# Kernel optimization log

Measured on AMD Instinct MI355X. Metric: run time of the kernel, lower is better.

The kernel has to match this reference:

```python
import math
import jax, jax.numpy as jnp
from jax import lax

D_MODEL = 1024
BATCH = 32
SEQ = 256
DEPTH = 2
DEC_BATCH = 8
DEC_SEQ = 1024

F32 = jnp.float32
GRID_W = 64
POS_BASE = 10000.0
EPS = 1e-6
N_DIR = 2
D_MIX = D_MODEL
N_MIXERS = 4
GROUP_W = D_MIX // N_MIXERS
D_FF = -(-8 * D_MODEL // (3 * 256)) * 256

HY_W = GROUP_W
HY_IN = 3 * HY_W
HY_SHORT = 3
HY_BANDS = 16
HY_EMB = 1 + 2 * HY_BANDS
HY_HIDDEN = 64
HY_DECAY_TARGET = 1e-2
HY_FAST = 0.3
HY_SLOW = 1.5

SSD_HEADDIM = 64
SSD_INNER = GROUP_W
SSD_HEADS = SSD_INNER // SSD_HEADDIM
SSD_GROUPS = 2
SSD_STATE = 64
SSD_CONV = 4
SSD_CHUNK = 64
SSD_XBC = SSD_INNER + 2 * SSD_GROUPS * SSD_STATE
SSD_IN = SSD_INNER + SSD_XBC + N_DIR * SSD_HEADS

LRU_W = GROUP_W
LRU_HEADS = 4
LRU_HD = LRU_W // LRU_HEADS
LRU_CONV = 4
LRU_C = 8.0
LRU_IN = 2 * LRU_W

GDN_HEAD_DIM = 64
GDN_HEADS = GROUP_W // GDN_HEAD_DIM
GDN_CONV = 4
GDN_CHUNK = 64
GDN_IN = 4 * GROUP_W + 2 * N_DIR * GDN_HEADS

IN_W = HY_IN + SSD_IN + LRU_IN + GDN_IN
IN_SPLITS = (HY_IN, HY_IN + SSD_IN, HY_IN + SSD_IN + LRU_IN)


def rmsnorm(x, g):
    xf = x.astype(F32)
    y = xf * lax.rsqrt(jnp.mean(xf * xf, axis=-1, keepdims=True) + EPS)
    return (y * g).astype(x.dtype)


def l2norm(x):
    return x * lax.rsqrt(jnp.sum(x * x, axis=-1, keepdims=True) + EPS)


def dwconv(x, w):
    K = w.shape[0]
    L = x.shape[1]
    left = K // 2
    xp = jnp.pad(x, ((0, 0), (left, K - 1 - left), (0, 0)))
    return sum(xp[:, j:j + L] * w[j] for j in range(K))


def grid_pos_embed(n_tokens):
    rows = n_tokens // GRID_W
    rr, cc = jnp.meshgrid(jnp.arange(rows, dtype=F32), jnp.arange(GRID_W, dtype=F32), indexing='ij')
    quarter = D_MODEL // 4
    omega = 1.0 / (POS_BASE ** (jnp.arange(quarter, dtype=F32) / quarter))
    def enc(pos):
        ang = pos.reshape(-1)[:, None] * omega[None, :]
        return jnp.concatenate([jnp.sin(ang), jnp.cos(ang)], axis=-1)
    return jnp.concatenate([enc(rr), enc(cc)], axis=-1)


def hyena_filters(L, p):
    t = jnp.linspace(0.0, 1.0, L, dtype=F32)[:, None]
    w = (2.0 * math.pi / L) * jnp.arange(L, dtype=F32)[:, None]
    bands = jnp.linspace(1e-4, HY_BANDS - 1, HY_BANDS, dtype=F32)[None, :]
    feats = jnp.concatenate([t, jnp.cos(bands * w), -jnp.sin(bands * w)], axis=-1)
    h = jnp.sin(p['hy_freq'][0] * (feats @ p['hy_w1'] + p['hy_b1']))
    h = jnp.sin(p['hy_freq'][1] * (h @ p['hy_w2'] + p['hy_b2']))
    h = (h @ p['hy_w3']).reshape(L, N_DIR, HY_W).astype(F32)
    max_decay = math.log(HY_DECAY_TARGET) / HY_FAST
    min_decay = math.log(HY_DECAY_TARGET) / HY_SLOW
    deltas = jnp.abs(jnp.linspace(min_decay, max_decay, HY_W, dtype=F32))
    h = h * jnp.exp(-t * deltas)[:, None, :]
    return h / jnp.sum(jnp.abs(h), axis=(0, 1), keepdims=True)


def hyena_mixer(u, p):
    L = u.shape[1]
    x0, x1, v = jnp.split(dwconv(u, p['hy_conv']), 3, axis=-1)
    filt = hyena_filters(L, p)
    z = v * x1
    n = 2 * L
    def conv_fft(s, h):
        spec = jnp.fft.rfft(s, n=n, axis=1) * jnp.fft.rfft(h, n=n, axis=0)[None]
        return jnp.fft.irfft(spec, n=n, axis=1)[:, :L]
    y = conv_fft(z, filt[:, 0]) + conv_fft(z[:, ::-1], filt[:, 1])[:, ::-1] + z * p['hy_bias']
    return x0 * y


def segsum(a):
    T = a.shape[-1]
    cs = jnp.cumsum(a, axis=-1)
    diff = cs[..., :, None] - cs[..., None, :]
    return jnp.where(jnp.tril(jnp.ones((T, T), dtype=bool)), diff, -jnp.inf)


def ssd_scan(x, a, b, c, s0):
    bsz, L, H, P = x.shape
    N = b.shape[-1]
    nc = L // SSD_CHUNK
    x = x.reshape(bsz, nc, SSD_CHUNK, H, P)
    b = b.reshape(bsz, nc, SSD_CHUNK, H, N)
    c = c.reshape(bsz, nc, SSD_CHUNK, H, N)
    a = a.reshape(bsz, nc, SSD_CHUNK, H).transpose(0, 3, 1, 2)
    acs = jnp.cumsum(a, axis=-1)
    y_diag = jnp.einsum('bclhn,bcshn,bhcls,bcshp->bclhp', c, b, jnp.exp(segsum(a)), x)
    decay_in = jnp.exp(acs[..., -1:] - acs)
    chunk_states = jnp.einsum('bclhn,bhcl,bclhp->bchpn', b, decay_in, x)
    chunk_states = jnp.concatenate([s0[:, None], chunk_states], axis=1)
    chunk_decay = jnp.exp(segsum(jnp.pad(acs[..., -1], ((0, 0), (0, 0), (1, 0)))))
    states = jnp.einsum('bhzc,bchpn->bzhpn', chunk_decay, chunk_states)
    y_off = jnp.einsum('bclhn,bchpn,bhcl->bclhp', c, states[:, :-1], jnp.exp(acs))
    return (y_diag + y_off).reshape(bsz, L, H, P), states[:, -1]


def ssd_mixer(u, s0, p):
    bsz, L, _ = u.shape
    s0 = s0.astype(F32)
    z, xbc, dt_raw = jnp.split(u, [SSD_INNER, SSD_INNER + SSD_XBC], axis=-1)
    xbc = jax.nn.silu(dwconv(xbc, p['ssd_conv']))
    xs, bm, cm = jnp.split(xbc, [SSD_INNER, SSD_INNER + SSD_GROUPS * SSD_STATE], axis=-1)
    xs = xs.reshape(bsz, L, SSD_HEADS, SSD_HEADDIM)
    rep = SSD_HEADS // SSD_GROUPS
    bm = jnp.repeat(bm.reshape(bsz, L, SSD_GROUPS, SSD_STATE), rep, axis=2)
    cm = jnp.repeat(cm.reshape(bsz, L, SSD_GROUPS, SSD_STATE), rep, axis=2)
    dt = jax.nn.softplus(dt_raw.reshape(bsz, L, N_DIR, SSD_HEADS) + p['ssd_dt_bias'])
    a = -jnp.exp(p['ssd_a_log']) * dt
    xdt = xs[:, :, None] * dt[..., None]
    y_f, s_f = ssd_scan(xdt[:, :, 0], a[:, :, 0], bm, cm, s0[:, 0])
    y_b, s_b = ssd_scan(xdt[:, ::-1, 1], a[:, ::-1, 1], bm[:, ::-1], cm[:, ::-1], s0[:, 1])
    y = y_f + y_b[:, ::-1] + xs * p['ssd_d'][:, None]
    y = y.reshape(bsz, L, SSD_INNER) * jax.nn.silu(z)
    return rmsnorm(y, p['ssd_norm']), jnp.stack([s_f, s_b], axis=1)


def linear_scan(a, b, h0):
    b = b.at[:, 0].add(a[:, 0] * h0)
    def combine(left, right):
        return left[0] * right[0], right[0] * left[1] + right[1]
    return lax.associative_scan(combine, (a, b), axis=1)[1]


def rglru_mixer(u, s0, p):
    bsz, L, _ = u.shape
    s0 = s0.astype(F32)
    xr, gate = jnp.split(u, 2, axis=-1)
    xc = dwconv(xr, p['lru_conv'])
    xh = xc.reshape(bsz, L, LRU_HEADS, LRU_HD)
    r = jax.nn.sigmoid(jnp.einsum('blhi,dhij->bldhj', xh, p['lru_w_r']).reshape(bsz, L, N_DIR, LRU_W) + p['lru_b_r'])
    i = jax.nn.sigmoid(jnp.einsum('blhi,dhij->bldhj', xh, p['lru_w_i']).reshape(bsz, L, N_DIR, LRU_W) + p['lru_b_i'])
    log_a = -LRU_C * r * jax.nn.softplus(-p['lru_lambda'])
    a = jnp.exp(log_a)
    bterm = jnp.sqrt(-jnp.expm1(2.0 * log_a)) * i * xc[:, :, None]
    h_f = linear_scan(a[:, :, 0], bterm[:, :, 0], s0[:, 0])
    h_b = linear_scan(a[:, ::-1, 1], bterm[:, ::-1, 1], s0[:, 1])
    y = (h_f + h_b[:, ::-1]) * jax.nn.gelu(gate)
    return y, jnp.stack([h_f[:, -1], h_b[:, -1]], axis=1)


def gated_delta_chunked(q, k, v, g, beta, s0):
    bsz, H, L, _ = q.shape
    Dv = v.shape[-1]
    C = GDN_CHUNK
    nc = L // C
    q, k, v = (t.reshape(bsz, H, nc, C, -1) for t in (q, k, v))
    gc = jnp.cumsum(g.reshape(bsz, H, nc, C), axis=-1)
    beta = beta.reshape(bsz, H, nc, C, 1)
    incl = jnp.tril(jnp.ones((C, C), dtype=bool))
    strict = jnp.tril(jnp.ones((C, C), dtype=bool), k=-1)
    diff = gc[..., :, None] - gc[..., None, :]
    decay = jnp.where(incl, jnp.exp(jnp.where(incl, diff, 0.0)), 0.0)
    kb = k * beta
    a_mat = jnp.where(strict, jnp.einsum('bhncd,bhnsd->bhncs', kb, k) * decay, 0.0)
    rhs = jnp.concatenate([v * beta, kb * jnp.exp(gc)[..., None]], axis=-1)
    sol = lax.linalg.triangular_solve(a_mat + jnp.eye(C, dtype=a_mat.dtype), rhs,
                                      left_side=True, lower=True, unit_diagonal=True)
    u, w = sol[..., :Dv], sol[..., Dv:]
    attn = jnp.where(incl, jnp.einsum('bhncd,bhnsd->bhncs', q, k) * decay, 0.0)
    def step(s, inp):
        q_i, k_i, u_i, w_i, gc_i, attn_i = inp
        v_new = u_i - jnp.einsum('bhcd,bhde->bhce', w_i, s)
        o = (jnp.einsum('bhcd,bhde->bhce', q_i * jnp.exp(gc_i)[..., None], s)
             + jnp.einsum('bhcs,bhse->bhce', attn_i, v_new))
        g_last = gc_i[..., -1:]
        s = (s * jnp.exp(g_last)[..., None]
             + jnp.einsum('bhcd,bhce->bhde', k_i * jnp.exp(g_last - gc_i)[..., None], v_new))
        return s, o
    xs = tuple(jnp.moveaxis(t, 2, 0) for t in (q, k, u, w, gc, attn))
    s_final, o = lax.scan(step, s0, xs)
    return jnp.moveaxis(o, 0, 2).reshape(bsz, H, L, Dv), s_final


def gdn_mixer(u, s0, p):
    bsz, L, _ = u.shape
    s0 = s0.astype(F32)
    qkv, zg, b_raw, a_raw = jnp.split(u, [3 * GROUP_W, 4 * GROUP_W, 4 * GROUP_W + N_DIR * GDN_HEADS], axis=-1)
    q, k, v = jnp.split(jax.nn.silu(dwconv(qkv, p['gdn_conv'])), 3, axis=-1)
    heads = lambda t: t.reshape(bsz, L, GDN_HEADS, GDN_HEAD_DIM).transpose(0, 2, 1, 3)
    q = l2norm(heads(q)) * (GDN_HEAD_DIM ** -0.5)
    k = l2norm(heads(k))
    v = heads(v)
    beta = jax.nn.sigmoid(b_raw.reshape(bsz, L, N_DIR, GDN_HEADS)).transpose(0, 2, 3, 1)
    g = (-jnp.exp(p['gdn_a_log'])
         * jax.nn.softplus(a_raw.reshape(bsz, L, N_DIR, GDN_HEADS) + p['gdn_dt_bias'])).transpose(0, 2, 3, 1)
    o_f, s_f = gated_delta_chunked(q, k, v, g[:, 0], beta[:, 0], s0[:, 0])
# ... rest of the reference not shown
```

## Files before the change

### kernel.hip

```cpp
#include <hip/hip_runtime.h>
#include <hip/hip_cooperative_groups.h>
#include <cstdio>
#include <cstdint>
namespace cg = cooperative_groups;

typedef _Float16 h16;
typedef _Float16 half8 __attribute__((ext_vector_type(8)));
typedef _Float16 half4 __attribute__((ext_vector_type(4)));
typedef float f32x4 __attribute__((ext_vector_type(4)));
#define LAS __attribute__((address_space(3)))
#ifndef GDN_ON
#define GDN_ON 1
#endif
#ifndef LRU_ON
#define LRU_ON 1
#endif
#ifndef SSD_ON
#define SSD_ON 1
#endif
#ifndef HY_ON
#define HY_ON 1
#endif

__device__ __forceinline__ int otid() { int t = threadIdx.x; asm volatile("" : "+v"(t)); return t; }
__device__ __forceinline__ int obid() { int b = blockIdx.x; asm volatile("" : "+s"(b)); return b; }
constexpr int NTOK = 16384, DM = 1024, INW = 3096, INWP = 3328, DFF = 2816;
constexpr int PROJ_LD = 3096;
constexpr int XLD = 2048;
constexpr float EPSF = 1e-6f;
constexpr int C_HY = 0, C_SSD = 768, C_LRU = 1544, C_GDN = 2056;
constexpr size_t OUT_LRU = 16777216, OUT_SSD = OUT_LRU + 32768, OUT_GDN = OUT_SSD + 2097152;
constexpr size_t WS_CTL = 0;
constexpr size_t WS_NORM = 4096;
constexpr size_t WS_BAR = 8192;
constexpr size_t WS_MOD = 24576;
constexpr size_t WS_HRAW = WS_MOD + 2ull * 9 * 6144 * 4;
constexpr size_t HRAW_L = 1280ull * 512;
constexpr size_t WS_G = WS_HRAW + 2 * HRAW_L * 4;
constexpr size_t G_L = 2560ull * 256;
constexpr size_t GR_L = 256ull * 2560;
constexpr float HY_SC = 256.f;
constexpr size_t WS_WIN = WS_G + 2 * G_L * 4;
constexpr size_t WS_WOUT = WS_WIN + 2ull * INWP * 1024 * 2;
constexpr size_t WS_WGU = WS_WOUT + 2ull * 1024 * 1024 * 2;
constexpr size_t WS_WD = WS_WGU + 2ull * 5632 * 1024 * 2;
constexpr size_t WS_H = WS_WD + 2ull * 1024 * 2816 * 2;
constexpr size_t WS_PROJ = WS_H + (size_t)NTOK * 1024 * 2;
constexpr size_t WS_TMP = WS_PROJ + (size_t)NTOK * PROJ_LD * 2;
constexpr size_t TMP_SZ = 2ull * NTOK * 256;
constexpr size_t WS_Z = WS_TMP + 3 * TMP_SZ * 2;
constexpr size_t WS_Y = WS_Z + (size_t)NTOK * 256 * 2;
constexpr size_t WS_END = WS_Z + (size_t)NTOK * 256 * 4;

struct Params {
  const float* in[40];
  float* out;
  unsigned char* ws;
};

__device__ __forceinline__ float siluf(float x) { return x * __builtin_amdgcn_rcpf(1.f + __expf(-x)); }
__device__ __forceinline__ float sigmf(float x) { return __builtin_amdgcn_rcpf(1.f + __expf(-x)); }
__device__ __forceinline__ float softplusf(float x) { return x > 20.f ? x : log1pf(__expf(x)); }
__device__ __forceinline__ float geluf(float x) { float u = 0.7978845608028654f * (x + 0.044715f * x * x * x); return 0.5f * x * (1.f + tanhf(u)); }
template <int CTRL> __device__ __forceinline__ float dppf(float x) {
  return __int_as_float(__builtin_amdgcn_update_dpp(0, __float_as_int(x), CTRL, 0xf, 0xf, true));
}
__device__ __forceinline__ float red8(float x) {
  x += dppf<0xB1>(x); x += dppf<0x4E>(x); x += dppf<0x141>(x); return x;
}
__device__ __forceinline__ float wave_sum(float x) {
#pragma unroll
  for (int o = 32; o > 0; o >>= 1) x += __shfl_xor(x, o);
  return x;
}
__device__ __forceinline__ void seqinfo(int seq, int& L, int& tokbase, bool& lat, int& b) {
  if (seq < 32) { L = 256; tokbase = seq * 256; lat = false; b = seq; }
  else { L = 1024; tokbase = 8192 + (seq - 32) * 1024; lat = true; b = seq - 32; }
}
__device__ __forceinline__ int modrow(int tok) { return tok < 8192 ? 0 : 1 + ((tok - 8192) >> 10); }

constexpr int BM = 256, BK = 64, HALF = 128, HT = HALF * BK, NXCD = 8, WGM = 8;
__device__ __forceinline__ int lds_byte(int r, int c) {
  int st = (r >> 4) * 2 + (c >> 5), rr = r & 15, cc = c & 31, ob = rr * 64 + cc * 2;
  return st * 1024 + (ob ^ (((ob >> 9) & 1) << 5));
}
__device__ __forceinline__ void stage_rc(int b, int& R, int& C) {
  int st = b / 1024, sb = b % 1024, swz = sb ^ (((sb >> 9) & 1) << 5);
  R = (st >> 1) * 16 + swz / 64; C = (st & 1) * 32 + (swz % 64) / 2;
}

struct Epi {
  int mode; h16* O; float* X; const float* ga;
  __device__ __forceinline__ void operator()(const f32x4 (&acc)[2][2][4][2], int brow, int bcol, int wr, int wc, int fr, int fq) const {
    if (mode == 0) {
#pragma unroll
      for (int ai = 0; ai < 2; ++ai)
#pragma unroll
        for (int m = 0; m < 4; ++m) {
          const int row = brow + ai * HALF + wr * 64 + m * 16 + fr;
#pragma unroll
          for (int bj = 0; bj < 2; ++bj) {
            const int col = bcol + bj * HALF + wc * 32 + fq * 8;
            if (col < INW) {
              const f32x4 v0 = acc[ai][bj][m][0], v1 = acc[ai][bj][m][1];
              half8 o = {(h16)v0[0], (h16)v0[1], (h16)v0[2], (h16)v0[3], (h16)v1[0], (h16)v1[1], (h16)v1[2], (h16)v1[3]};
              *(half8*)(O + (size_t)row * PROJ_LD + col) = o;
            }
          }
        }
    } else if (mode == 1) {
      const float* g = ga + (size_t)modrow(brow) * 6144;
#pragma unroll
      for (int bj = 0; bj < 2; ++bj) {
        const int col = bcol + bj * HALF + wc * 32 + fq * 8;
        const f32x4 g0 = *(const f32x4*)(g + col), g1 = *(const f32x4*)(g + col + 4);
#pragma unroll
        for (int ai = 0; ai < 2; ++ai)
#pragma unroll
          for (int m = 0; m < 4; ++m) {
            const int row = brow + ai * HALF + wr * 64 + m * 16 + fr;
            half8* px = (half8*)((h16*)X + (size_t)row * XLD + col);
            const half8 xh = *px;
            const f32x4 a0 = g0 * acc[ai][bj][m][0], a1 = g1 * acc[ai][bj][m][1];
            half8 o;
#pragma unroll
            for (int e = 0; e < 4; ++e) { o[e] = (h16)((float)xh[e] + a0[e]); o[4 + e] = (h16)((float)xh[4 + e] + a1[e]); }
            *px = o;
          }
      }
    } else {
      const int cbase = (bcol >> 1) + wc * 32 + fq * 8;
#pragma unroll
      for (int ai = 0; ai < 2; ++ai)
#pragma unroll
        for (int m = 0; m < 4; ++m) {
// ... 368 lines not shown
__device__ __forceinline__ void load_raw3(Raw3& r, const h16* __restrict__ proj, int tokbase, int L, int t0, int tl,
                                          int col0, int col1, int col2, int ecol0, int ecol1) {
  const int cols[3] = {col0, col1, col2};
#pragma unroll
  for (int g = 0; g < 3; ++g)
#pragma unroll
    for (int j = 0; j < 4; ++j) {
      const int tt = t0 + tl + j - 2;
      half8 z = {0, 0, 0, 0, 0, 0, 0, 0};
      r.v[g][j] = (tt >= 0 && tt < L) ? *(const half8*)(proj + (size_t)(tokbase + tt) * PROJ_LD + cols[g]) : z;
    }
  const h16* rowp = proj + (size_t)(tokbase + t0 + tl) * PROJ_LD;
  r.e0 = rowp[ecol0]; r.e1 = rowp[ecol1];
}
__device__ __forceinline__ void conv_silu8(const Raw3& r, int g, const float* __restrict__ cw, int C, int ch, float (&val)[8]) {
#pragma unroll
  for (int i = 0; i < 8; ++i) val[i] = 0.f;
#pragma unroll
  for (int j = 0; j < 4; ++j) {
    const f32x4 wa = *(const f32x4*)(cw + j * C + ch), wb = *(const f32x4*)(cw + j * C + ch + 4);
#pragma unroll
    for (int i = 0; i < 4; ++i) { val[i] += (float)r.v[g][j][i] * wa[i]; val[4 + i] += (float)r.v[g][j][4 + i] * wb[i]; }
  }
#pragma unroll
  for (int i = 0; i < 8; ++i) val[i] = siluf(val[i]);
}
__device__ __forceinline__ void st8(float* d, const float (&v)[8]) {
  *(f32x4*)d = (f32x4){v[0], v[1], v[2], v[3]}; *(f32x4*)(d + 4) = (f32x4){v[4], v[5], v[6], v[7]};
}

constexpr int LDH = 72;
__device__ __forceinline__ void mm64(f32x4 (&acc)[2], const h16* A, const h16* B, int w, int lane) {
  const int fr = lane & 15, kq = lane >> 4, r0 = (w >> 1) * 16, c0 = (w & 1) * 32;
#pragma unroll
  for (int ks = 0; ks < 2; ++ks) {
    const half8 a = *(const half8*)(A + (r0 + fr) * LDH + ks * 32 + kq * 8);
#pragma unroll
    for (int nt = 0; nt < 2; ++nt) {
      const half8 b = *(const half8*)(B + (c0 + nt * 16 + fr) * LDH + ks * 32 + kq * 8);
      acc[nt] = __builtin_amdgcn_mfma_f32_16x16x32_f16(a, b, acc[nt], 0, 0, 0);
    }
  }
}
__device__ __forceinline__ void st8h(h16* d, const float (&v)[8]) {
  half8 o;
#pragma unroll
  for (int i = 0; i < 8; ++i) o[i] = (h16)v[i];
  *(half8*)d = o;
}

__device__ void ssd_item(const Params& p, int l, int seq, int dir, int h, float* sm) {
  int L, tokbase, b; bool lat; seqinfo(seq, L, tokbase, lat, b);
  const h16* proj = (const h16*)(p.ws + WS_PROJ);
  h16* tmp = (h16*)(p.ws + WS_TMP) + (size_t)dir * NTOK * 256;
  h16* mC = (h16*)sm; h16* mB = mC + 64 * LDH; h16* mBT = mB + 64 * LDH; h16* mXT = mBT + 64 * LDH;
  h16* mXTw = mXT + 64 * LDH; h16* mM = mXTw + 64 * LDH; h16* mS = mM + 64 * LDH;
  float* sX = (float*)(mS + 64 * LDH);
  float* sdt = sX + 4096; float* sa = sdt + 64; float* sacs = sa + 64; float* cwl = sacs + 64;
  const int tid = otid(), tl = tid >> 3, part = tid & 7, w = tid >> 6, lane = tid & 63, g = h >> 1;
  const int fr = lane & 15, kq = lane >> 4, r0 = (w >> 1) * 16, c0 = (w & 1) * 32;
  const int col0 = 1024 + h * 64 + part * 8, col1 = 1280 + g * 64 + part * 8, col2 = 1408 + g * 64 + part * 8;
  const int ecol = 1536 + dir * 4 + h;
  const float* cw = p.in[22] + l * 4 * 512;
  const float Aneg = -expf(p.in[24][l * 8 + dir * 4 + h]), dtb = p.in[23][l * 8 + dir * 4 + h], Dh = p.in[25][l * 4 + h];
  f32x4 Sacc[2];
  __syncthreads();
  for (int idx = tid; idx < 768; idx += 512) {
    const int gg = idx >> 8, jj = (idx >> 6) & 3, ii = idx & 63;
    cwl[idx] = cw[jj * 512 + (gg == 0 ? h * 64 : (gg == 1 ? 256 + g * 64 : 384 + g * 64)) + ii];
  }
#pragma unroll
  for (int nt = 0; nt < 2; ++nt)
#pragma unroll
    for (int r = 0; r < 4; ++r) {
      const int pp = r0 + kq * 4 + r, nn = c0 + nt * 16 + fr;
      float v = 0.f;
      if (lat) v = p.in[3][((((size_t)(b * 2 + l) * 2 + dir) * 4 + h) * 64 + pp) * 64 + nn];
      Sacc[nt][r] = v;
      mS[pp * LDH + nn] = (h16)v;
    }
  const int nch = L >> 6;
  Raw3 raw;
  const int tle = dir ? 63 - tl : tl;
  load_raw3(raw, proj, tokbase, L, (dir ? nch - 1 : 0) * 64, tle, col0, col1, col2, ecol, ecol);
  for (int ci = 0; ci < nch; ++ci) {
    const int t0 = (dir ? nch - 1 - ci : ci) * 64;
    __syncthreads();
    {
      float val[8];
      conv_silu8(raw, 0, cwl, 64, part * 8, val);
      st8(sX + tl * 64 + part * 8, val);
#pragma unroll
      for (int i = 0; i < 8; ++i) mXT[(part * 8 + i) * LDH + tl] = (h16)val[i];
      conv_silu8(raw, 1, cwl + 256, 64, part * 8, val);
      st8h(mB + tl * LDH + part * 8, val);
#pragma unroll
      for (int i = 0; i < 8; ++i) mBT[(part * 8 + i) * LDH + tl] = (h16)val[i];
      conv_silu8(raw, 2, cwl + 512, 64, part * 8, val);
      st8h(mC + tl * LDH + part * 8, val);
      if (part == 0) { const float dt = softplusf((float)raw.e0 + dtb); sdt[tl] = dt; sa[tl] = Aneg * dt; }
    }
    __syncthreads();
    if (ci + 1 < nch) load_raw3(raw, proj, tokbase, L, (dir ? nch - 2 - ci : ci + 1) * 64, tle, col0, col1, col2, ecol, ecol);
    if (w == 0) {
      float v = sa[lane];
#pragma unroll
      for (int o = 1; o < 64; o <<= 1) { const float t = __shfl_up(v, o); if (lane >= o) v += t; }
      sacs[lane] = v;
    }
    __syncthreads();
    const float aL = sacs[63];
    {
      const int pp = tid >> 3, tb = (tid & 7) * 8;
      const half8 xv = *(const half8*)(mXT + pp * LDH + tb);
      half8 o;
#pragma unroll
      for (int i = 0; i < 8; ++i) o[i] = (h16)((float)xv[i] * sdt[tb + i] * __expf(aL - sacs[tb + i]));
      *(half8*)(mXTw + pp * LDH + tb) = o;
    }
    f32x4 a1[2] = {{0.f, 0.f, 0.f, 0.f}, {0.f, 0.f, 0.f, 0.f}}, a3[2] = {{0.f, 0.f, 0.f, 0.f}, {0.f, 0.f, 0.f, 0.f}};
    mm64(a1, mC, mB, w, lane);
    mm64(a3, mC, mS, w, lane);
#pragma unroll
    for (int nt = 0; nt < 2; ++nt)
#pragma unroll
      for (int r = 0; r < 4; ++r) {
        const int tau = r0 + kq * 4 + r, sg = c0 + nt * 16 + fr;
        const float m = (sg <= tau) ? a1[nt][r] * __expf(sacs[tau] - sacs[sg]) * sdt[sg] : 0.f;
        mM[tau * LDH + sg] = (h16)m;
      }
    __syncthreads();
    f32x4 a2[2] = {{0.f, 0.f, 0.f, 0.f}, {0.f, 0.f, 0.f, 0.f}};
    mm64(a2, mM, mXT, w, lane);
#pragma unroll
    for (int nt = 0; nt < 2; ++nt)
#pragma unroll
      for (int r = 0; r < 4; ++r) {
        const int tau = r0 + kq * 4 + r, pp = c0 + nt * 16 + fr;
        float y = a2[nt][r] + __expf(sacs[tau]) * a3[nt][r];
        if (dir == 0) y += Dh * sX[tau * 64 + pp];
        const int t = dir ? t0 + 63 - tau : t0 + tau;
        tmp[(size_t)(tokbase + t) * 256 + h * 64 + pp] = (h16)y;
      }
    {
      const float eL = __expf(aL);
      Sacc[0] *= eL; Sacc[1] *= eL;
      mm64(Sacc, mXTw, mBT, w, lane);
    }
    __syncthreads();
#pragma unroll
    for (int nt = 0; nt < 2; ++nt)
#pragma unroll
      for (int r = 0; r < 4; ++r) mS[(r0 + kq * 4 + r) * LDH + c0 + nt * 16 + fr] = (h16)Sacc[nt][r];
  }
  if (!lat) {
#pragma unroll
    for (int nt = 0; nt < 2; ++nt)
#pragma unroll
      for (int r = 0; r < 4; ++r)
        p.out[OUT_SSD + ((((size_t)(b * 2 + l) * 2 + dir) * 4 + h) * 64 + r0 + kq * 4 + r) * 64 + c0 + nt * 16 + fr] = Sacc[nt][r];
  }
}

#define ACC_FOR(nt, r, ROW, COL) _Pragma("unroll") for (int nt = 0; nt < 2; ++nt) _Pragma("unroll") for (int r = 0; r < 4; ++r) \
    for (int ROW = r0 + kq * 4 + r, COL = c0 + nt * 16 + fr, _once = 1; _once; _once = 0)

__device__ void gdn_item(const Params& p, int l, int seq, int dir, int h, float* sm) {
  int L, tokbase, b; bool lat; seqinfo(seq, L, tokbase, lat, b);
  const h16* proj = (const h16*)(p.ws + WS_PROJ);
  h16* tmp = (h16*)(p.ws + WS_TMP) + 2 * TMP_SZ + (size_t)dir * NTOK * 256;
  constexpr int MS = 64 * LDH;
  h16* mQ = (h16*)sm; h16* mK = mQ + MS; h16* mKwT = mK + MS; h16* mVbT = mKwT + MS; h16* mKbgT = mVbT + MS; h16* mAt = mKbgT + MS;
  h16* mW = mAt + MS; h16* mVnT = mW + MS; h16* mST = mVnT + MS;
  float* sAT = (float*)(mST + MS);
  float* sU = sAT + 4096;
  float* sg = sU + 4096; float* sbeta = sg + 64; float* sgc = sbeta + 64;
  const int tid = otid(), tl = tid >> 3, part = tid & 7, w = tid >> 6, lane = tid & 63;
  const int fr = lane & 15, kq = lane >> 4, r0 = (w >> 1) * 16, c0 = (w & 1) * 32;
  const int ecolb = C_GDN + 1024 + dir * 4 + h, ecola = C_GDN + 1032 + dir * 4 + h;
  const h16* qkvn = (const h16*)(p.ws + WS_H);
  const float Aneg = -expf(p.in[35][l * 8 + dir * 4 + h]), dtb = p.in[34][l * 8 + dir * 4 + h];
  f32x4 Sacc[2];
  __syncthreads();
  ACC_FOR(nt, r, dd, ee) {
    float v = 0.f;
    if (lat) v = p.in[4][((((size_t)(b * 2 + l) * 2 + dir) * 4 + h) * 64 + dd) * 64 + ee];
    Sacc[nt][r] = v;
    mST[ee * LDH + dd] = (h16)v;
  }
  const int nch = L >> 6;
  const int tle = dir ? 63 - tl : tl;
  half8 rq, rk, rv; h16 re0, re1;
  auto loadraw = [&](int t0) {
    const size_t tok = (size_t)(tokbase + t0 + tle);
    const h16* qp = qkvn + tok * 768 + h * 64 + part * 8;
    rq = *(const half8*)qp; rk = *(const half8*)(qp + 256); rv = *(const half8*)(qp + 512);
    re0 = proj[tok * PROJ_LD + ecolb]; re1 = proj[tok * PROJ_LD + ecola];
  };
  loadraw((dir ? nch - 1 : 0) * 64);
  for (int ci = 0; ci < nch; ++ci) {
    const int t0 = (dir ? nch - 1 - ci : ci) * 64;
    __syncthreads();
    float kval[8]; float beta_t;
    {
      *(half8*)(mQ + tl * LDH + part * 8) = rq;
      *(half8*)(mK + tl * LDH + part * 8) = rk;
      beta_t = sigmf((float)re0);
#pragma unroll
      for (int i = 0; i < 8; ++i) { kval[i] = (float)rk[i]; mVbT[(part * 8 + i) * LDH + tl] = (h16)((float)rv[i] * beta_t); }
      if (part == 0) { sbeta[tl] = beta_t; sg[tl] = Aneg * softplusf((float)re1 + dtb); }
    }
    __syncthreads();
    if (ci + 1 < nch) loadraw((dir ? nch - 2 - ci : ci + 1) * 64);
    if (w == 0) {
      float v = sg[lane];
#pragma unroll
      for (int o = 1; o < 64; o <<= 1) { const float t = __shfl_up(v, o); if (lane >= o) v += t; }
      sgc[lane] = v;
    }
    __syncthreads();
    const float gL = sgc[63];
    {
      const float gct = sgc[tl], e1 = __expf(gL - gct), e2 = beta_t * __expf(gct);
#pragma unroll
      for (int i = 0; i < 8; ++i) {
        mKwT[(part * 8 + i) * LDH + tl] = (h16)(kval[i] * e1);
        mKbgT[(part * 8 + i) * LDH + tl] = (h16)(kval[i] * e2);
      }
    }
    {
      f32x4 kk[2] = {{0.f, 0.f, 0.f, 0.f}, {0.f, 0.f, 0.f, 0.f}}, qk[2] = {{0.f, 0.f, 0.f, 0.f}, {0.f, 0.f, 0.f, 0.f}};
      mm64(kk, mK, mK, w, lane);
      mm64(qk, mQ, mK, w, lane);
      ACC_FOR(nt, r, cc, ssx) {
        const float dec = (ssx <= cc) ? __expf(sgc[cc] - sgc[ssx]) : 0.f;
        sAT[ssx * 64 + (cc & 3) * 16 + (cc >> 2)] = (ssx < cc) ? sbeta[cc] * kk[nt][r] * dec : 0.f;
        mAt[cc * LDH + ssx] = (h16)(qk[nt][r] * dec);
      }
    }
    __syncthreads();
    {
      const int jc = tid >> 2, rg = tid & 3;
      const h16* src = (jc < 64) ? (mVbT + jc * LDH) : (mKbgT + (jc - 64) * LDH);
      float x[16];
#pragma unroll
      for (int i = 0; i < 16; ++i) x[i] = (float)src[4 * i + rg];
#pragma unroll
      for (int g4 = 0; g4 < 16; ++g4) {
        f32x4 a[4][4];
#pragma unroll
        for (int q = 0; q < 4; ++q)
#pragma unroll
          for (int i4 = (g4 & ~3); i4 < 16; i4 += 4) a[q][i4 >> 2] = *(const f32x4*)(sAT + (4 * g4 + q) * 64 + rg * 16 + i4);
#pragma unroll
        for (int q = 0; q < 4; ++q) {
          float xc;
          if (q == 0) xc = dppf<0x00>(x[g4]); else if (q == 1) xc = dppf<0x55>(x[g4]); else if (q == 2) xc = dppf<0xAA>(x[g4]); else xc = dppf<0xFF>(x[g4]);
#pragma unroll
          for (int i4 = (g4 & ~3); i4 < 16; i4 += 4)
#pragma unroll
            for (int u = 0; u < 4; ++u) if (i4 + u >= g4) x[i4 + u] -= a[q][i4 >> 2][u] * xc;
        }
      }
      if (jc < 64) {
#pragma unroll
        for (int i = 0; i < 16; ++i) sU[(4 * i + rg) * 64 + jc] = x[i];
      } else {
#pragma unroll
        for (int i = 0; i < 16; ++i) mW[(4 * i + rg) * LDH + jc - 64] = (h16)x[i];
      }
    }
    __syncthreads();
    f32x4 O1[2] = {{0.f, 0.f, 0.f, 0.f}, {0.f, 0.f, 0.f, 0.f}};
    {
      f32x4 ws_[2] = {{0.f, 0.f, 0.f, 0.f}, {0.f, 0.f, 0.f, 0.f}};
      mm64(ws_, mW, mST, w, lane);
      mm64(O1, mQ, mST, w, lane);
      ACC_FOR(nt, r, cc, ee) mVnT[ee * LDH + cc] = (h16)(sU[cc * 64 + ee] - ws_[nt][r]);
    }
    __syncthreads();
    {
      f32x4 O2[2] = {{0.f, 0.f, 0.f, 0.f}, {0.f, 0.f, 0.f, 0.f}};
      mm64(O2, mAt, mVnT, w, lane);
      ACC_FOR(nt, r, cc, ee) {
        const float o = __expf(sgc[cc]) * O1[nt][r] + O2[nt][r];
        const int t = dir ? t0 + 63 - cc : t0 + cc;
        tmp[(size_t)(tokbase + t) * 256 + h * 64 + ee] = (h16)o;
      }
      const float eL = __expf(gL);
      Sacc[0] *= eL; Sacc[1] *= eL;
      mm64(Sacc, mKwT, mVnT, w, lane);
      ACC_FOR(nt, r, dd, ee) mST[ee * LDH + dd] = (h16)Sacc[nt][r];
    }
  }
  if (!lat) {
    ACC_FOR(nt, r, dd, ee) p.out[OUT_GDN + ((((size_t)(b * 2 + l) * 2 + dir) * 4 + h) * 64 + dd) * 64 + ee] = Sacc[nt][r];
  }
}

__device__ void lru_item(const Params& p, int l, int seq, int dir, int h, float* sm) {
  int L, tokbase, b; bool lat; seqinfo(seq, L, tokbase, lat, b);
  const h16* proj = (const h16*)(p.ws + WS_PROJ);
  h16* tmp = (h16*)(p.ws + WS_TMP) + TMP_SZ + (size_t)dir * NTOK * 256;
  h16* sWr = (h16*)sm; h16* sWi = sWr + 64 * LDH; h16* sx16 = sWi + 64 * LDH;
  float* sxc = (float*)(sx16 + 64 * LDH);
  float* sa = sxc + 4096; float* sb = sa + 4096; float* sP = sb + 4096; float* sB = sP + 512; float* shc = sB + 512;
  const int tid = otid(), tl = tid >> 3, part = tid & 7, w = tid >> 6, lane = tid & 63;
  const int fr = lane & 15, kq = lane >> 4, r0 = (w >> 1) * 16, c0 = (w & 1) * 32;
  const float* cw = p.in[27] + l * 4 * 256;
  __syncthreads();
  {
    const float* wr = p.in[28] + ((size_t)(l * 2 + dir) * 4 + h) * 4096;
// ... 49 lines not shown
#pragma unroll
      for (int nt = 0; nt < 2; ++nt)
#pragma unroll
        for (int r = 0; r < 4; ++r) {
          const int tau = r0 + kq * 4 + r, jc = c0 + nt * 16 + fr;
          const float rg = sigmf(ar[nt][r] + cbr[nt]), ig = sigmf(ai[nt][r] + cbi[nt]);
          const float la = clam[nt] * rg;
          sa[tau * 64 + jc] = __expf(la);
          sb[tau * 64 + jc] = sqrtf(-expm1f(2.f * la)) * ig * sxc[tau * 64 + jc];
        }
    }
    __syncthreads();
    float av[8], bv[8], P = 1.f, Bv = 0.f;
#pragma unroll
    for (int q = 0; q < 8; ++q) {
      av[q] = sa[(sc * 8 + q) * 64 + j]; bv[q] = sb[(sc * 8 + q) * 64 + j];
      Bv = av[q] * Bv + bv[q]; P *= av[q];
    }
    sP[sc * 64 + j] = P; sB[sc * 64 + j] = Bv;
    __syncthreads();
    float hin = shc[j];
    for (int s2 = 0; s2 < sc; ++s2) hin = sP[s2 * 64 + j] * hin + sB[s2 * 64 + j];
#pragma unroll
    for (int q = 0; q < 8; ++q) {
      hin = av[q] * hin + bv[q];
      const int tau = sc * 8 + q, t = dir ? t0 + 63 - tau : t0 + tau;
      tmp[(size_t)(tokbase + t) * 256 + h * 64 + j] = (h16)hin;
    }
    __syncthreads();
    if (sc == 7) shc[j] = hin;
  }
  __syncthreads();
  if (!lat && tid < 64) p.out[OUT_LRU + ((size_t)(b * 2 + l) * 2 + dir) * 256 + h * 64 + tid] = shc[tid];
}

__device__ void hyena_zpre_phase(const Params& p, int l, float* sm) {
  const int tid = otid(), wave = tid >> 6, lane = tid & 63, c = lane * 4;
  const h16* proj = (const h16*)(p.ws + WS_PROJ);
  h16* zT = (h16*)(p.ws + WS_Z);
  h16* zl = (h16*)sm;
  const float* hc = p.in[14] + l * 3 * 768;
  f32x4 wx[3], wv[3];
#pragma unroll
  for (int j = 0; j < 3; ++j) { wx[j] = *(const f32x4*)(hc + j * 768 + 256 + c); wv[j] = *(const f32x4*)(hc + j * 768 + 512 + c); }
  for (int tile = obid(); tile < 256; tile += gridDim.x) {
    const int tok0 = tile * 64, Lm = tok0 >= 8192 ? 1023 : 255;
    __syncthreads();
    half4 lx[8][3], lv[8][3];
#pragma unroll
    for (int u = 0; u < 8; ++u) {
      const int tok = tok0 + wave * 8 + u, pos = tok & Lm;
#pragma unroll
      for (int j = 0; j < 3; ++j) {
        const int pp = pos + j - 1;
        half4 zz = {0, 0, 0, 0};
        const bool ok = (pp >= 0 && pp <= Lm);
        const h16* pr = proj + (size_t)(tok + j - 1) * PROJ_LD;
        lx[u][j] = ok ? *(const half4*)(pr + 256 + c) : zz;
        lv[u][j] = ok ? *(const half4*)(pr + 512 + c) : zz;
      }
    }
#pragma unroll
    for (int u = 0; u < 8; ++u) {
      half4 o;
#pragma unroll
      for (int q = 0; q < 4; ++q) {
        const float cx = (float)lx[u][0][q] * wx[0][q] + (float)lx[u][1][q] * wx[1][q] + (float)lx[u][2][q] * wx[2][q];
        const float cv = (float)lv[u][0][q] * wv[0][q] + (float)lv[u][1][q] * wv[1][q] + (float)lv[u][2][q] * wv[2][q];
        o[q] = (h16)(cx * cv);
      }
      *(half4*)(zl + (wave * 8 + u) * 264 + c) = o;
    }
    __syncthreads();
    {
      const int cc = tid >> 1, hf = tid & 1;
#pragma unroll
      for (int q = 0; q < 4; ++q) {
        half8 o;
#pragma unroll
        for (int i = 0; i < 8; ++i) o[i] = zl[(hf * 32 + q * 8 + i) * 264 + cc];
        *(half8*)(zT + (size_t)cc * NTOK + tok0 + hf * 32 + q * 8) = o;
      }
    }
  }
}

__device__ void gdn_pre_phase(const Params& p, int l) {
  const int wave = otid() >> 6, lane = otid() & 63, c = lane * 4;
  const h16* proj = (const h16*)(p.ws + WS_PROJ);
  h16* qkvn = (h16*)(p.ws + WS_H);
  const float* cw = p.in[33] + l * 4 * 768;
  f32x4 wq[3][4];
#pragma unroll
  for (int g = 0; g < 3; ++g)
#pragma unroll
    for (int j = 0; j < 4; ++j) wq[g][j] = *(const f32x4*)(cw + j * 768 + g * 256 + c);
  for (int tk = obid() * 8 + wave; tk < 8192; tk += gridDim.x * 8) {
    half4 ld[2][3][4];
#pragma unroll
    for (int u = 0; u < 2; ++u) {
      const int tok = tk + u * 8192, Lm = u ? 1023 : 255, pos = tok & Lm;
#pragma unroll
      for (int j = 0; j < 4; ++j) {
        const int pp = pos + j - 2;
        const bool ok = (pp >= 0 && pp <= Lm);
        const h16* pr = proj + (size_t)(tok + j - 2) * PROJ_LD + C_GDN + c;
        half4 zz = {0, 0, 0, 0};
#pragma unroll
        for (int g = 0; g < 3; ++g) ld[u][g][j] = ok ? *(const half4*)(pr + g * 256) : zz;
      }
    }
#pragma unroll
    for (int u = 0; u < 2; ++u) {
      const int tok = tk + u * 8192;
#pragma unroll
      for (int g = 0; g < 3; ++g) {
        f32x4 a = {0.f, 0.f, 0.f, 0.f};
#pragma unroll
        for (int j = 0; j < 4; ++j)
#pragma unroll
          for (int q = 0; q < 4; ++q) a[q] += (float)ld[u][g][j][q] * wq[g][j][q];
#pragma unroll
        for (int q = 0; q < 4; ++q) a[q] = siluf(a[q]);
        if (g < 2) {
          float ss = a[0] * a[0] + a[1] * a[1] + a[2] * a[2] + a[3] * a[3];
          ss += __shfl_xor(ss, 1); ss += __shfl_xor(ss, 2); ss += __shfl_xor(ss, 4); ss += __shfl_xor(ss, 8);
          const float rs = rsqrtf(ss + EPSF) * (g == 0 ? 0.125f : 1.f);
          a *= rs;
        }
        half4 o = {(h16)a[0], (h16)a[1], (h16)a[2], (h16)a[3]};
        *(half4*)(qkvn + (size_t)tok * 768 + g * 256 + c) = o;
      }
    }
  }
}

__device__ void hyena_item(const Params& p, int l, int grp, int c, float* sm) {
  const int tid = otid(), w = tid >> 6, lane = tid & 63, fr = lane & 15, kq = lane >> 4;
  const int L = grp ? 1024 : 256, LP = L + 8;
  h16* zs = (h16*)sm;
  h16* Rs = zs + 8192 + 512;
  const h16* zT = (const h16*)(p.ws + WS_Z) + (size_t)c * NTOK + (grp ? 8192 : 0);
  const h16* GR = (const h16*)(p.ws + WS_G) + (size_t)l * GR_L + (grp ? 256 * 512 : 0) + (size_t)c * (2 * L);
  h16* yT = (h16*)(p.ws + WS_Y) + (size_t)c * NTOK + (grp ? 8192 : 0);
  __syncthreads();
  {
    const int e0 = tid * 16, bb = e0 / L, ss = e0 % L;
    const half8 v0 = *(const half8*)(zT + e0), v1 = *(const half8*)(zT + e0 + 8);
    *(half8*)(zs + bb * LP + ss) = v0; *(half8*)(zs + bb * LP + ss + 8) = v1;
    if (tid * 8 < 2 * L) *(half8*)(Rs + tid * 8) = *(const half8*)(GR + tid * 8);
  }
  __syncthreads();
  f32x4 acc[4];
#pragma unroll
  for (int q = 0; q < 4; ++q) acc[q] = (f32x4){0.f, 0.f, 0.f, 0.f};
  if (grp) {
    const int bsel = fr & 7, u = fr >> 3;
#pragma unroll 1
    for (int bb = -1; bb < 32; ++bb) {
      const int sblk = bb + u;
      half8 bv = {0, 0, 0, 0, 0, 0, 0, 0};
      if (sblk >= 0 && sblk < 32) bv = *(const half8*)(zs + bsel * LP + 32 * sblk + kq * 8);
#pragma unroll
      for (int sg = 0; sg < 4; ++sg) {
        const int aL = 8 * w + (sg & 1) + (sg >> 1) * 4;
        const int m0 = L - 1 - 16 * aL + 32 * bb - fr + kq * 8;
// ... 222 lines not shown
    if (threadIdx.x == 0) (void)xb_add(&bar[XB_XCNT(b.x)], 1u);
    return b;
}
__device__ __forceinline__ void xcd_barrier_complete(unsigned* bar, unsigned x, unsigned& nloc, unsigned& nx) {
    const unsigned G = gridDim.x * gridDim.y * gridDim.z;
    unsigned sum, cnt, mine, sp = 0u;
    for (;;) {
        sum = 0u; cnt = 0u; mine = 0u;
#pragma unroll
        for (unsigned j = 0; j < 16; ++j) { const unsigned c = xb_ld(&bar[XB_XCNT(j)]); sum += c; cnt += (c > 0u) ? 1u : 0u; mine = (j == x) ? c : mine; }
        if (sum == G) break;
        __builtin_amdgcn_s_sleep(1);
        if ((++sp & 255u) == 0u) { if (xb_ld(&bar[XB_TMO])) break; if (sp > XB_SPIN_CAP) { atomicAdd(&bar[XB_TMO], 1u); break; } }
    }
    nloc = mine > 0u ? mine : 1u; nx = cnt > 0u ? cnt : 1u;
}

__device__ __forceinline__ void xcd_barrier(const XcdBarrier& b) {
    asm volatile("s_waitcnt vmcnt(0)" ::: "memory");
    __syncthreads();
    if (threadIdx.x == 0) {
        unsigned* bar = b.bar;
        __builtin_amdgcn_s_waitcnt(0);
        unsigned nloc = b.st[0], nx = b.st[1];
        if (nloc == 0u) { xcd_barrier_complete(bar, b.x, nloc, nx); b.st[0] = nloc; b.st[1] = nx; }
        const unsigned old = xb_add(&bar[XB_XSUB(b.x)], 1u);
        const unsigned gen = old / nloc;
        if (old + 1u == (gen + 1u) * nloc) {
            __builtin_amdgcn_fence(__ATOMIC_RELEASE, "agent");
            asm volatile("s_waitcnt vmcnt(0)" ::: "memory");
            const unsigned og = xb_add(&bar[XB_TOP], 1u);
            const unsigned tg = og / nx;
            if (og + 1u == (tg + 1u) * nx) xb_add(&bar[XB_TOPGEN], 1u);
            else XB_SPIN(xb_ld(&bar[XB_TOPGEN]) == tg, bar);
            __builtin_amdgcn_fence(__ATOMIC_ACQUIRE, "agent");
            xb_add(&bar[XB_XGEN(b.x)], 1u);
            asm volatile("s_waitcnt vmcnt(0)" ::: "memory");
        } else {
            XB_SPIN(xb_ld(&bar[XB_XGEN(b.x)]) == gen, bar);
            __builtin_amdgcn_fence(__ATOMIC_ACQUIRE, "agent");
            asm volatile("s_waitcnt vmcnt(0)" ::: "memory");
        }
    }
    __syncthreads();
}


#ifndef REP_MASK
#define REP_MASK 0
#endif
#ifndef GEMM_ON
#define GEMM_ON 1
#endif
#ifndef MIX_ON
#define MIX_ON 1
#endif
__global__ void __launch_bounds__(512) mega(Params p) {
  extern __shared__ __attribute__((aligned(16))) char shm_raw[];
  float* sm = (float*)shm_raw;
  LAS unsigned char* lds = (LAS unsigned char*)shm_raw;
  cg::grid_group grid = cg::this_grid();
  __shared__ uint4 xb_words;
  if (threadIdx.x == 0) xb_words = make_uint4(0u, 0u, 0u, 0u);
  __syncthreads();
  XcdBarrier xb = xcd_barrier_post((unsigned*)(p.ws + WS_BAR), (volatile LAS unsigned*)&xb_words);
  const float* mod = (const float*)(p.ws + WS_MOD);
  for (int ph = 0; ph < 20; ++ph) {
   const int nrep = (ph >= 2 && ((REP_MASK >> ((ph - 2) % 9)) & 1)) ? 2 : 1;
   for (int rep = 0; rep < nrep; ++rep) {
    if (ph == 0) {
      for (int it = obid(); it < 768 + 640 + 544; it += gridDim.x) {
        if (it < 768) mod_item(p, it, sm);
        else if (it < 768 + 640) hraw_item(p, it - 768, sm);
        else wconv_item(p, it - 1408, sm);
      }
    } else if (ph == 1) {
      for (int it = obid(); it < 320; it += gridDim.x) filt2_item(p, it);
      normmod_phase(p, 0, 0);
    } else {
      const int l = (ph - 2) / 9, kk9 = (ph - 2) % 9, k = kk9 == 0 ? 0 : kk9 - 1;
      if (kk9 == 1) {
        hyena_zpre_phase(p, l, sm);
        gdn_pre_phase(p, l);
      } else if (k == 0 || k == 3 || k == 5 || k == 6) {
        Epi e; const h16* A; const h16* Bt; int N, K;
        if (k == 0) { e.mode = 0; e.O = (h16*)(p.ws + WS_PROJ); e.X = nullptr; e.ga = nullptr;
                      A = (const h16*)(p.ws + WS_H); Bt = (const h16*)(p.ws + WS_WIN) + (size_t)l * INWP * 1024; N = 3072; K = 1024; }
        else if (k == 3) { e.mode = 1; e.O = nullptr; e.X = p.out; e.ga = mod + (size_t)l * 9 * 6144 + 2048;
                      A = (const h16*)(p.ws + WS_H); Bt = (const h16*)(p.ws + WS_WOUT) + (size_t)l * 1024 * 1024; N = 1024; K = 1024; }
        else if (k == 5) { e.mode = 2; e.O = (h16*)(p.ws + WS_PROJ); e.X = nullptr; e.ga = nullptr;
                      A = (const h16*)(p.ws + WS_H); Bt = (const h16*)(p.ws + WS_WGU) + (size_t)l * 5632 * 1024; N = 5632; K = 1024; }
        else { e.mode = 1; e.O = nullptr; e.X = p.out; e.ga = mod + (size_t)l * 9 * 6144 + 5120;
                      A = (const h16*)(p.ws + WS_PROJ); Bt = (const h16*)(p.ws + WS_WD) + (size_t)l * 1024 * DFF; N = 1024; K = DFF; }
        if (GEMM_ON) gemm_phase(A, Bt, NTOK, N, K, e, lds);
        if (k == 0) inproj_tail_phase(p, l);
      } else if (k == 1) {
        if (MIX_ON) mixers_phase(p, l + 2 * rep, l, sm);
      } else if (k == 2) {
        finalize_phase(p, l, sm);
      } else {
        const int which = (k == 4) ? 2 : (l == 0 ? 1 : 3);
        normmod_phase(p, (k == 7 && l == 0) ? 1 : l, which);
      }
    }
    if (p.ws == nullptr) grid.sync();
    if (ph != 19 || rep + 1 < nrep) xcd_barrier(xb);
   }
  }
}

constexpr int LDS_BYTES = 8 * HT * 2;

extern "C" void kernel_launch(void* const* d_in, const int* in_sizes, int n_in, void* d_out, int out_size, void* d_ws, size_t ws_size,
                              hipStream_t stream) {
  static int grid_blocks = 0;
  if (grid_blocks == 0) {
    int dev = 0, cus = 0, per_cu = 0;
    hipGetDevice(&dev);
    hipDeviceGetAttribute(&cus, hipDeviceAttributeMultiprocessorCount, dev);
    hipFuncSetAttribute((const void*)mega, hipFuncAttributeMaxDynamicSharedMemorySize, LDS_BYTES);
    hipOccupancyMaxActiveBlocksPerMultiprocessor(&per_cu, (const void*)mega, 512, LDS_BYTES);
    if (per_cu < 1) { fprintf(stderr, "occupancy query says %d blocks/CU\n", per_cu); per_cu = 1; }
    grid_blocks = cus * per_cu;
    if (ws_size < WS_END) { fprintf(stderr, "workspace too small: %zu < %zu\n", ws_size, (size_t)WS_END); grid_blocks = -1; }
  }
  if (grid_blocks < 0) return;
  Params p{};
  for (int i = 0; i < 40; ++i) p.in[i] = (const float*)d_in[i];
  p.out = (float*)d_out; p.ws = (unsigned char*)d_ws;
  if (hipMemsetAsync((char*)d_ws + WS_CTL, 0, WS_HRAW - WS_CTL, stream) != hipSuccess) fprintf(stderr, "memset failed\n");
  void* args[] = {&p};
  hipError_t e = hipLaunchCooperativeKernel((const void*)mega, dim3(grid_blocks), dim3(512), args, LDS_BYTES, stream);
  if (e != hipSuccess) fprintf(stderr, "cooperative launch failed: %s (grid %d)\n", hipGetErrorString(e), grid_blocks);
}
```

Before: 1.599 ms.

## Precompute SSD and DeltaNet chunk decay cumsums in a pre-phase

Adds a decay_pre_phase that computes softplus dt, log-decay values and their per-64-token-chunk prefix sums (and DeltaNet beta) for all heads and directions, storing them in a new workspace region. The SSD and DeltaNet chunk scans then load these precomputed values with the prefetch, removing one __syncthreads and the wave-0 shuffle scan from every chunk iteration. This shortens the serial critical path inside the mixer loops. In exchange it adds an extra grid-wide pass plus additional global memory traffic and workspace.

```diff
diff --git a/kernel.hip b/kernel.hip
--- a/kernel.hip
+++ b/kernel.hip
@@ -50,7 +50,8 @@
 constexpr size_t TMP_SZ = 2ull * NTOK * 256;
 constexpr size_t WS_Z = WS_TMP + 3 * TMP_SZ * 2;
 constexpr size_t WS_Y = WS_Z + (size_t)NTOK * 256 * 2;
-constexpr size_t WS_END = WS_Z + (size_t)NTOK * 256 * 4;
+constexpr size_t WS_DEC = WS_Z + (size_t)NTOK * 256 * 4;
+constexpr size_t WS_END = WS_DEC + 4ull * 8 * NTOK * 4;
 
 struct Params {
   const float* in[40];
@@ -585,7 +586,11 @@
   const int nch = L >> 6;
   Raw3 raw;
   const int tle = dir ? 63 - tl : tl;
+  const float* dacs = (const float*)(p.ws + WS_DEC) + (size_t)(dir * 4 + h) * NTOK + tokbase;
+  const float* ddt = dacs + (size_t)8 * NTOK;
+  float pacs, pdt;
   load_raw3(raw, proj, tokbase, L, (dir ? nch - 1 : 0) * 64, tle, col0, col1, col2, ecol, ecol);
+  pacs = dacs[(dir ? nch - 1 : 0) * 64 + tle]; pdt = ddt[(dir ? nch - 1 : 0) * 64 + tle];
   for (int ci = 0; ci < nch; ++ci) {
     const int t0 = (dir ? nch - 1 - ci : ci) * 64;
     __syncthreads();
@@ -601,17 +606,14 @@
       for (int i = 0; i < 8; ++i) mBT[(part * 8 + i) * LDH + tl] = (h16)val[i];
       conv_silu8(raw, 2, cwl + 512, 64, part * 8, val);
       st8h(mC + tl * LDH + part * 8, val);
-      if (part == 0) { const float dt = softplusf((float)raw.e0 + dtb); sdt[tl] = dt; sa[tl] = Aneg * dt; }
-    }
-    __syncthreads();
-    if (ci + 1 < nch) load_raw3(raw, proj, tokbase, L, (dir ? nch - 2 - ci : ci + 1) * 64, tle, col0, col1, col2, ecol, ecol);
-    if (w == 0) {
-      float v = sa[lane];
-#pragma unroll
-      for (int o = 1; o < 64; o <<= 1) { const float t = __shfl_up(v, o); if (lane >= o) v += t; }
-      sacs[lane] = v;
-    }
-    __syncthreads();
+      if (part == 0) { sdt[tl] = pdt; sacs[tl] = pacs; }
+    }
+    __syncthreads();
+    if (ci + 1 < nch) {
+      const int tn = (dir ? nch - 2 - ci : ci + 1) * 64;
+      load_raw3(raw, proj, tokbase, L, tn, tle, col0, col1, col2, ecol, ecol);
+      pacs = dacs[tn + tle]; pdt = ddt[tn + tle];
+    }
     const float aL = sacs[63];
     {
       const int pp = tid >> 3, tb = (tid & 7) * 8;
@@ -693,12 +695,14 @@
   }
   const int nch = L >> 6;
   const int tle = dir ? 63 - tl : tl;
-  half8 rq, rk, rv; h16 re0, re1;
+  half8 rq, rk, rv; float pgc, pbe, pgl;
+  const float* dgc = (const float*)(p.ws + WS_DEC) + (size_t)(16 + dir * 4 + h) * NTOK + tokbase;
+  const float* dbe = dgc + (size_t)8 * NTOK;
   auto loadraw = [&](int t0) {
     const size_t tok = (size_t)(tokbase + t0 + tle);
     const h16* qp = qkvn + tok * 768 + h * 64 + part * 8;
     rq = *(const half8*)qp; rk = *(const half8*)(qp + 256); rv = *(const half8*)(qp + 512);
-    re0 = proj[tok * PROJ_LD + ecolb]; re1 = proj[tok * PROJ_LD + ecola];
+    pgc = dgc[t0 + tle]; pbe = dbe[t0 + tle]; pgl = dgc[t0 + (dir ? 0 : 63)];
   };
   loadraw((dir ? nch - 1 : 0) * 64);
   for (int ci = 0; ci < nch; ++ci) {
@@ -708,29 +712,20 @@
     {
       *(half8*)(mQ + tl * LDH + part * 8) = rq;
       *(half8*)(mK + tl * LDH + part * 8) = rk;
-      beta_t = sigmf((float)re0);
-#pragma unroll
-      for (int i = 0; i < 8; ++i) { kval[i] = (float)rk[i]; mVbT[(part * 8 + i) * LDH + tl] = (h16)((float)rv[i] * beta_t); }
-      if (part == 0) { sbeta[tl] = beta_t; sg[tl] = Aneg * softplusf((float)re1 + dtb); }
-    }
-    __syncthreads();
-    if (ci + 1 < nch) loadraw((dir ? nch - 2 - ci : ci + 1) * 64);
-    if (w == 0) {
-      float v = sg[lane];
-#pragma unroll
-      for (int o = 1; o < 64; o <<= 1) { const float t = __shfl_up(v, o); if (lane >= o) v += t; }
-      sgc[lane] = v;
-    }
-    __syncthreads();
-    const float gL = sgc[63];
-    {
-      const float gct = sgc[tl], e1 = __expf(gL - gct), e2 = beta_t * __expf(gct);
+      beta_t = pbe;
+      const float gct = pgc, e1 = __expf(pgl - gct), e2 = beta_t * __expf(gct);
 #pragma unroll
       for (int i = 0; i < 8; ++i) {
+        kval[i] = (float)rk[i];
+        mVbT[(part * 8 + i) * LDH + tl] = (h16)((float)rv[i] * beta_t);
         mKwT[(part * 8 + i) * LDH + tl] = (h16)(kval[i] * e1);
         mKbgT[(part * 8 + i) * LDH + tl] = (h16)(kval[i] * e2);
       }
-    }
+      if (part == 0) { sbeta[tl] = beta_t; sgc[tl] = gct; }
+    }
+    const float gL = pgl;
+    __syncthreads();
+    if (ci + 1 < nch) loadraw((dir ? nch - 2 - ci : ci + 1) * 64);
     {
       f32x4 kk[2] = {{0.f, 0.f, 0.f, 0.f}, {0.f, 0.f, 0.f, 0.f}}, qk[2] = {{0.f, 0.f, 0.f, 0.f}, {0.f, 0.f, 0.f, 0.f}};
       mm64(kk, mK, mK, w, lane);
@@ -946,6 +941,29 @@
         *(half8*)(zT + (size_t)cc * NTOK + tok0 + hf * 32 + q * 8) = o;
       }
     }
+  }
+}
+
+__device__ void decay_pre_phase(const Params& p, int l) {
+  const int wave = otid() >> 6, lane = otid() & 63;
+  const h16* proj = (const h16*)(p.ws + WS_PROJ);
+  float* dec = (float*)(p.ws + WS_DEC);
+  for (int task = obid() * 8 + wave; task < 4096; task += gridDim.x * 8) {
+    const int c = task >> 4, k = task & 15, kind = k >> 3, dir = (k >> 2) & 1, h = k & 3;
+    const int t = c * 64 + (dir ? 63 - lane : lane);
+    const h16* pr = proj + (size_t)t * PROJ_LD;
+    float g, aux;
+    if (kind == 0) {
+      const float dt = softplusf((float)pr[1536 + dir * 4 + h] + p.in[23][l * 8 + dir * 4 + h]);
+      g = -expf(p.in[24][l * 8 + dir * 4 + h]) * dt; aux = dt;
+    } else {
+      aux = sigmf((float)pr[C_GDN + 1024 + dir * 4 + h]);
+      g = -expf(p.in[35][l * 8 + dir * 4 + h]) * softplusf((float)pr[C_GDN + 1032 + dir * 4 + h] + p.in[34][l * 8 + dir * 4 + h]);
+    }
+#pragma unroll
+    for (int o = 1; o < 64; o <<= 1) { const float tt = __shfl_up(g, o); if (lane >= o) g += tt; }
+    dec[((size_t)(kind * 2 + 0) * 8 + dir * 4 + h) * NTOK + t] = g;
+    dec[((size_t)(kind * 2 + 1) * 8 + dir * 4 + h) * NTOK + t] = aux;
   }
 }
 
@@ -1334,6 +1352,7 @@
       if (kk9 == 1) {
         hyena_zpre_phase(p, l, sm);
         gdn_pre_phase(p, l);
+        decay_pre_phase(p, l);
       } else if (k == 0 || k == 3 || k == 5 || k == 6) {
         Epi e; const h16* A; const h16* Bt; int N, K;
         if (k == 0) { e.mode = 0; e.O = (h16*)(p.ws + WS_PROJ); e.X = nullptr; e.ga = nullptr;
```

After: 1.575 ms. About the same (-1.5%).
